# Kernel tuning notes

Measured on AMD Instinct MI355X. Metric: run time of the kernel, lower is better.

The kernel has to match this reference:

```python
import jax, jax.numpy as jnp
from jax import lax

D_MODEL = 2048
BATCH = 4
SEQ = 2048
DEPTH = 1
DEC_BATCH = 128
DEC_SEQ = 8

MIX_WIDTH = D_MODEL
C_CONV = MIX_WIDTH // 2
CONV_WIDTH = 31
RWKV_HEAD_DIM = 64
RWKV_WIDTH = MIX_WIDTH - C_CONV
RWKV_HEADS = RWKV_WIDTH // RWKV_HEAD_DIM
DECAY_LORA = 96
A_LORA = 96
GATE_LORA = 256
N_RWKV_COLS = 3 * RWKV_WIDTH + DECAY_LORA + A_LORA + GATE_LORA
N_IN_COLS = 2 * C_CONV + N_RWKV_COLS
N_MEM = 256
XA_HEADS = 4
XA_HEAD_DIM = D_MODEL // XA_HEADS
D_FF = 11 * D_MODEL // 4
FFN_CONV_WIDTH = 3
RMS_EPS = 1e-6
LN_EPS = 1e-5
GN_EPS = 64e-5


def rms_norm(x, g):
    xf = x.astype(jnp.float32)
    y = xf * lax.rsqrt(jnp.mean(xf * xf, axis=-1, keepdims=True) + RMS_EPS)
    return (y * g.astype(jnp.float32)).astype(x.dtype)


def layer_norm(x, g, b):
    xf = x.astype(jnp.float32)
    mu = jnp.mean(xf, axis=-1, keepdims=True)
    var = jnp.mean(jnp.square(xf - mu), axis=-1, keepdims=True)
    y = (xf - mu) * lax.rsqrt(var + LN_EPS) * g.astype(jnp.float32) + b.astype(jnp.float32)
    return y.astype(x.dtype)


def causal_dwconv(u, past, w, bias):
    k = w.shape[0]
    t = u.shape[1]
    full = jnp.concatenate([past.astype(u.dtype), u], axis=1)
    wf = w.astype(jnp.float32)
    acc = bias.astype(jnp.float32)
    for j in range(k):
        acc = acc + full[:, j:j + t].astype(jnp.float32) * wf[j]
    return acc.astype(u.dtype), full[:, t:]


def wkv_step(S, inp):
    r, w, k, v, a, b = inp
    sa = jnp.einsum('bhij,bhj->bhi', S, a)
    S = S * w[:, :, None, :] + sa[..., None] * b[:, :, None, :] + v[..., None] * k[:, :, None, :]
    y = jnp.einsum('bhij,bhj->bhi', S, r)
    return S, y


def rwkv7_mix(xs, wkv, p):
    f32 = jnp.float32
    b_, t_ = xs.shape[:2]
    W = RWKV_WIDTH
    heads = lambda z: z.reshape(b_, t_, RWKV_HEADS, RWKV_HEAD_DIM)
    r = xs[..., :W].astype(f32)
    k = xs[..., W:2 * W].astype(f32)
    v = xs[..., 2 * W:3 * W].astype(f32)
    o = 3 * W
    wd = xs[..., o:o + DECAY_LORA]
    ad = xs[..., o + DECAY_LORA:o + DECAY_LORA + A_LORA]
    gd = xs[..., o + DECAY_LORA + A_LORA:]
    w_log = -jax.nn.softplus(-(p['w0'] + jnp.tanh(wd) @ p['w_lora']).astype(f32)) - 0.5
    decay = jnp.exp(-jnp.exp(w_log))
    a = jax.nn.sigmoid((p['a0'] + ad @ p['a_lora']).astype(f32))
    g = (jax.nn.sigmoid(gd) @ p['g_lora']).astype(f32)
    kk = heads(k * p['k_k'].astype(f32))
    kk = kk / jnp.maximum(jnp.sqrt(jnp.sum(kk * kk, axis=-1, keepdims=True)), 1e-12)
    k = k * (1.0 + (a - 1.0) * p['k_a'].astype(f32))
    rh, kh, vh, ah = heads(r), heads(k), heads(v), heads(a)
    seq = tuple(jnp.moveaxis(z, 1, 0) for z in (rh, heads(decay), kh, vh, -kk, kk * ah))
    S_new, ys = lax.scan(wkv_step, wkv.astype(f32), seq)
    y = jnp.moveaxis(ys, 0, 1)
    mu = jnp.mean(y, axis=-1, keepdims=True)
    var = jnp.mean(jnp.square(y - mu), axis=-1, keepdims=True)
    yn = ((y - mu) * lax.rsqrt(var + GN_EPS)).reshape(b_, t_, W)
    yn = yn * p['ln_x_g'].astype(f32) + p['ln_x_b'].astype(f32)
    bonus = jnp.sum(rh * kh * heads(jnp.broadcast_to(p['r_k'].astype(f32), r.shape)), axis=-1, keepdims=True) * vh
    out = (yn + bonus.reshape(b_, t_, W)) * g
    return out.astype(xs.dtype), S_new


def memory_kv(mem, p):
    b_ = mem.shape[0]
    m = rms_norm(mem, p['norm_mem'])
    k = (m @ p['w_k']).reshape(b_, N_MEM, XA_HEADS, XA_HEAD_DIM)
    v = (m @ p['w_v']).reshape(b_, N_MEM, XA_HEADS, XA_HEAD_DIM)
    return k, v


def trunk_layer(x, mem_k, mem_v, conv_buf, shift, wkv, ffn_buf, p):
    b_, t_ = x.shape[:2]
    h = rms_norm(x, p['norm_mix_pre'])
    proj = h @ p['w_in']
    glu = proj[..., :C_CONV] * jax.nn.sigmoid(proj[..., C_CONV:2 * C_CONV])
    cv, new_conv = causal_dwconv(glu, conv_buf, p['conv_dw'], p['conv_dw_b'])
    cv = jax.nn.silu(layer_norm(cv, p['conv_ln_g'], p['conv_ln_b']))
    pr = proj[..., 2 * C_CONV:]
    prev = jnp.concatenate([shift[:, None].astype(pr.dtype), pr[:, :-1]], axis=1)
    xs = pr + (prev - pr) * p['rwkv_mu']
    new_shift = pr[:, -1]
    rw, new_wkv = rwkv7_mix(xs, wkv, p)
    mix = jnp.concatenate([cv, rw.astype(cv.dtype)], axis=-1) @ p['w_out']
    x = x + rms_norm(mix, p['norm_mix_post'])
    h = rms_norm(x, p['norm_xa_pre'])
    q = (h @ p['w_q']).reshape(b_, t_, XA_HEADS, XA_HEAD_DIM)
    s = jnp.einsum('bthd,bmhd->bhtm', q, mem_k.astype(q.dtype)).astype(jnp.float32) * (XA_HEAD_DIM ** -0.5)
    attn = jax.nn.softmax(s, axis=-1).astype(x.dtype)
    o = jnp.einsum('bhtm,bmhd->bthd', attn, mem_v.astype(x.dtype)).reshape(b_, t_, XA_HEADS * XA_HEAD_DIM)
    x = x + rms_norm(o @ p['w_o'], p['norm_xa_post'])
    h = rms_norm(x, p['norm_ffn_pre'])
    up = h @ p['w_up']
    uc, new_ffn = causal_dwconv(up, ffn_buf, p['ffn_dw'], p['ffn_dw_b'])
    act = jax.nn.silu(uc[..., :D_FF]) * uc[..., D_FF:]
    x = x + rms_norm(act @ p['w_down'], p['norm_ffn_post'])
    return x, new_conv, new_shift, new_wkv, new_ffn


def setup_inputs(seed: int = 0) -> dict:
    key = jax.random.key(seed)
    ks = iter(jax.random.split(key, 64))
    nrm = lambda shape, s=1.0: jax.random.normal(next(ks), shape, jnp.float32) * s
    gain = lambda n: 1.0 + nrm((DEPTH, n), 0.05)
    L = DEPTH
    return {
        'x_prompt': nrm((BATCH, SEQ, D_MODEL)),
        'x_sample': nrm((DEC_BATCH, DEC_SEQ, D_MODEL)),
        'cache_mem_k': nrm((L, DEC_BATCH, N_MEM, XA_HEADS, XA_HEAD_DIM)),
        'cache_mem_v': nrm((L, DEC_BATCH, N_MEM, XA_HEADS, XA_HEAD_DIM)),
        'state_conv': nrm((L, DEC_BATCH, CONV_WIDTH - 1, C_CONV), 0.5),
        'state_shift': nrm((L, DEC_BATCH, N_RWKV_COLS)),
        'state_wkv': nrm((L, DEC_BATCH, RWKV_HEADS, RWKV_HEAD_DIM, RWKV_HEAD_DIM), 0.1),
        'state_ffn': nrm((L, DEC_BATCH, FFN_CONV_WIDTH - 1, 2 * D_FF)),
        'mem_prompt': nrm((BATCH, N_MEM, D_MODEL)),
        'norm_mix_pre': gain(D_MODEL),
        'w_in': nrm((L, D_MODEL, N_IN_COLS), D_MODEL ** -0.5),
        'conv_dw': nrm((L, CONV_WIDTH, C_CONV), CONV_WIDTH ** -0.5),
        'conv_dw_b': nrm((L, C_CONV), 0.02),
        'conv_ln_g': gain(C_CONV),
        'conv_ln_b': nrm((L, C_CONV), 0.02),
        'rwkv_mu': jax.random.uniform(next(ks), (L, N_RWKV_COLS), jnp.float32),
        'w0': jax.random.uniform(next(ks), (L, RWKV_WIDTH), jnp.float32, -6.0, 1.0),
        'w_lora': nrm((L, DECAY_LORA, RWKV_WIDTH), 0.1 * DECAY_LORA ** -0.5),
        'a0': nrm((L, RWKV_WIDTH), 0.1),
        'a_lora': nrm((L, A_LORA, RWKV_WIDTH), 0.1 * A_LORA ** -0.5),
        'g_lora': nrm((L, GATE_LORA, RWKV_WIDTH), GATE_LORA ** -0.5),
        'k_k': 0.85 + nrm((L, RWKV_WIDTH), 0.05),
        'k_a': 1.0 + nrm((L, RWKV_WIDTH), 0.05),
        'r_k': nrm((L, RWKV_WIDTH), 0.1),
        'ln_x_g': gain(RWKV_WIDTH),
        'ln_x_b': nrm((L, RWKV_WIDTH), 0.02),
        'w_out': nrm((L, MIX_WIDTH, D_MODEL), MIX_WIDTH ** -0.5),
        'norm_mix_post': gain(D_MODEL),
        'norm_xa_pre': gain(D_MODEL),
        'norm_mem': gain(D_MODEL),
        'w_q': nrm((L, D_MODEL, XA_HEADS * XA_HEAD_DIM), D_MODEL ** -0.5),
        'w_k': nrm((L, D_MODEL, XA_HEADS * XA_HEAD_DIM), D_MODEL ** -0.5),
        'w_v': nrm((L, D_MODEL, XA_HEADS * XA_HEAD_DIM), D_MODEL ** -0.5),
        'w_o': nrm((L, XA_HEADS * XA_HEAD_DIM, D_MODEL), (XA_HEADS * XA_HEAD_DIM) ** -0.5),
        'norm_xa_post': gain(D_MODEL),
        'norm_ffn_pre': gain(D_MODEL),
        'w_up': nrm((L, D_MODEL, 2 * D_FF), D_MODEL ** -0.5),
        'ffn_dw': nrm((L, FFN_CONV_WIDTH, 2 * D_FF), FFN_CONV_WIDTH ** -0.5),
        'ffn_dw_b': nrm((L, 2 * D_FF), 0.02),
        'w_down': nrm((L, D_FF, D_MODEL), D_FF ** -0.5),
        'norm_ffn_post': gain(D_MODEL),
    }


def reference(x_prompt, x_sample, cache_mem_k, cache_mem_v, state_conv, state_shift, state_wkv, state_ffn,
              mem_prompt, norm_mix_pre, w_in, conv_dw, conv_dw_b, conv_ln_g, conv_ln_b, rwkv_mu, w0, w_lora,
              a0, a_lora, g_lora, k_k, k_a, r_k, ln_x_g, ln_x_b, w_out, norm_mix_post, norm_xa_pre, norm_mem,
              w_q, w_k, w_v, w_o, norm_xa_post, norm_ffn_pre, w_up, ffn_dw, ffn_dw_b, w_down, norm_ffn_post):
    bp = x_prompt.shape[0]
    dt = x_prompt.dtype
    yp, ys = x_prompt, x_sample
    conv_p, conv_s, shift_p, shift_s, wkv_p, wkv_s, ffn_p, ffn_s, memk_p, memv_p = ([] for _ in range(10))
    for l in range(DEPTH):
        p = {'norm_mix_pre': norm_mix_pre[l], 'w_in': w_in[l], 'conv_dw': conv_dw[l], 'conv_dw_b': conv_dw_b[l],
             'conv_ln_g': conv_ln_g[l], 'conv_ln_b': conv_ln_b[l], 'rwkv_mu': rwkv_mu[l], 'w0': w0[l],
             'w_lora': w_lora[l], 'a0': a0[l], 'a_lora': a_lora[l], 'g_lora': g_lora[l], 'k_k': k_k[l],
             'k_a': k_a[l], 'r_k': r_k[l], 'ln_x_g': ln_x_g[l], 'ln_x_b': ln_x_b[l], 'w_out': w_out[l],
             'norm_mix_post': norm_mix_post[l], 'norm_xa_pre': norm_xa_pre[l], 'norm_mem': norm_mem[l],
             'w_q': w_q[l], 'w_k': w_k[l], 'w_v': w_v[l], 'w_o': w_o[l], 'norm_xa_post': norm_xa_post[l],
             'norm_ffn_pre': norm_ffn_pre[l], 'w_up': w_up[l], 'ffn_dw': ffn_dw[l], 'ffn_dw_b': ffn_dw_b[l],
             'w_down': w_down[l], 'norm_ffn_post': norm_ffn_post[l]}
        mk, mv = memory_kv(mem_prompt, p)
        yp, c1, s1, w1, f1 = trunk_layer(
            yp, mk, mv,
            jnp.zeros((bp, CONV_WIDTH - 1, C_CONV), dt),
            jnp.zeros((bp, N_RWKV_COLS), dt),
            jnp.zeros((bp, RWKV_HEADS, RWKV_HEAD_DIM, RWKV_HEAD_DIM), jnp.float32),
            jnp.zeros((bp, FFN_CONV_WIDTH - 1, 2 * D_FF), dt), p)
        ys, c2, s2, w2, f2 = trunk_layer(ys, cache_mem_k[l], cache_mem_v[l], state_conv[l], state_shift[l],
                                         state_wkv[l], state_ffn[l], p)
        conv_p.append(c1); conv_s.append(c2); shift_p.append(s1); shift_s.append(s2)
        wkv_p.append(w1); wkv_s.append(w2); ffn_p.append(f1); ffn_s.append(f2)
        memk_p.append(mk); memv_p.append(mv)
    return (yp, ys, jnp.stack(conv_p), jnp.stack(conv_s), jnp.stack(shift_p), jnp.stack(shift_s),
            jnp.stack(wkv_p), jnp.stack(wkv_s), jnp.stack(ffn_p), jnp.stack(ffn_s),
            jnp.stack(memk_p), jnp.stack(memv_p))
```

## Files before the change

kernel.hip:

```cpp
#include <hip/hip_runtime.h>
#include <hip/hip_cooperative_groups.h>
#include <cstdio>
#include <cstdint>
namespace cg = cooperative_groups;
constexpr int D = 2048, MP = 8192, MS = 1024, M = MP + MS, SEQ = 2048, TS = 8, NBP = 4, NBS = 128;
constexpr int CC = 1024, CW = 31, RW = 1024, RH = 16, HD = 64;
constexpr int NRC = 3520, NRCP = 3584, NINP = 5632;
constexpr int NMEM = 256, XH = 4, XD = 512, DFF = 5632, DFF2 = 11264;
namespace pg8 {
#define PG8_LAS __attribute__((address_space(3)))
typedef unsigned short bf16_t;
typedef short bf16x8 __attribute__((ext_vector_type(8)));
typedef float f32x4 __attribute__((ext_vector_type(4)));
typedef unsigned u32x4 __attribute__((ext_vector_type(4)));
constexpr int BM = 256, BK = 64, HALF = 128, HTB = HALF * BK * 2  , STAGE_BYTES = 8 * HTB, NXCD = 8, WGM = 8;

__host__ __device__ __forceinline__ int lds_byte(int r, int c) { const int st = (r >> 4) * 2 + (c >> 5), rr = r & 15, cc = c & 31, ob = rr * 64 + cc * 2; return st * 1024 + (ob ^ (((ob >> 9) & 1) << 5)); }
__host__ __device__ __forceinline__ void stage_rc(int b, int& R, int& C) { const int st = b / 1024, sb = b % 1024, swz = sb ^ (((sb >> 9) & 1) << 5); R = (st >> 1) * 16 + swz / 64; C = (st & 1) * 32 + (swz % 64) / 2; }
__host__ __device__ __forceinline__ int perm32(int rho) { const int n = rho >> 4, i = rho & 15; return 8 * (i >> 2) + 4 * n + (i & 3); }

struct Unit { int pm, pn, ks; };
struct Gemm { const bf16_t* A; const bf16_t* Bt; int M, N, K, ld; };

struct StaticOrder {
// ... 798 lines not shown
    unsigned char* ws = wsbase(P);
    const int b = chain >> 4, h = chain & 15, m0 = MP + 8 * b;
    const bf16* ub = (const bf16*)(ws + WS_SI) + (size_t)m0 * RW + h * 64; constexpr size_t SBS = SB_STRIDE / 2;
    const float* uw = (const float*)(ws + WS_SW) + (size_t)m0 * RW + h * 64;
    float* Y = (float*)(ws + WS_Y);
    const int rowl = C.lane >> 4, cl = C.lane & 15, irow = half * 32 + C.wave * 4 + rowl, lo = 4 * cl;
    const f32x4 s4 = *(const f32x4*)(swkv + ((size_t)chain * 64 + irow) * 64 + 4 * cl);
    f32x2 S01 = (f32x2){s4[0], s4[1]}, S23 = (f32x2){s4[2], s4[3]};
    float yk = 0.f;
#pragma unroll 4
    for (int t = 0; t < 8; ++t) {
        const bf16* ut = ub + t * RW;
        const f32x4 r4 = ld_bf4(ut + 0 * SBS + lo), k4 = ld_bf4(ut + 1 * SBS + lo), a4 = ld_bf4(ut + 3 * SBS + lo), b4 = ld_bf4(ut + 4 * SBS + lo);
        const f32x4 w4 = *(const f32x4*)(uw + t * RW + lo); const float v = bflo((unsigned)(ut + 2 * SBS)[irow]);
        float y; SCAN_STEP(S01, S23, r4, w4, k4, a4, b4, v, y);
        yk = (cl == t) ? y : yk;
    }
    if (cl < 8) Y[(size_t)(m0 + cl) * RW + h * 64 + irow] = yk;
    *(f32x4*)(P.out + O_WS + ((size_t)chain * 64 + irow) * 64 + 4 * cl) = (f32x4){S01[0], S01[1], S23[0], S23[1]};
}

__device__ __forceinline__ void post_row(const Params& P, int row, int lane) {
    unsigned char* ws = wsbase(P);
    const float* Y = (const float*)(ws + WS_Y) + (size_t)row * RW + 16 * lane;
    const bf16* V = (const bf16*)(ws + WS_SI) + 2 * (SB_STRIDE / 2) + (size_t)row * RW + 16 * lane;
    const bf16* G = (const bf16*)(ws + WS_G) + (size_t)row * RW + 16 * lane;
    const float bon = ((const float*)(ws + WS_BON))[(size_t)row * RH + (lane >> 2)];
    float y[16], s = 0.f;
#pragma unroll
    for (int q = 0; q < 4; ++q) { const f32x4 t = *(const f32x4*)(Y + 4 * q); y[4 * q] = t[0]; y[4 * q + 1] = t[1]; y[4 * q + 2] = t[2]; y[4 * q + 3] = t[3]; s += (t[0] + t[1]) + (t[2] + t[3]); }
    s += __shfl_xor(s, 1); s += __shfl_xor(s, 2);
    const float mu = s * (1.0f / 64.0f); float q2 = 0.f;
#pragma unroll
    for (int e = 0; e < 16; ++e) { y[e] -= mu; q2 += y[e] * y[e]; }
    q2 += __shfl_xor(q2, 1); q2 += __shfl_xor(q2, 2);
    const float rstd = rsqrtf(q2 * (1.0f / 64.0f) + 64e-5f);
    const float* lg = inp(P, I_LNXG) + 16 * lane; const float* lb = inp(P, I_LNXB) + 16 * lane;
    unsigned o[8];
#pragma unroll
    for (int q = 0; q < 4; ++q) { const f32x4 g4 = *(const f32x4*)(lg + 4 * q), b4 = *(const f32x4*)(lb + 4 * q), v4 = ld_bf4(V + 4 * q), gg = ld_bf4(G + 4 * q);
        float r[4];
#pragma unroll
        for (int e = 0; e < 4; ++e) r[e] = (y[4 * q + e] * rstd * g4[e] + b4[e] + bon * v4[e]) * gg[e];
        o[2 * q] = pk2(r[0], r[1]); o[2 * q + 1] = pk2(r[2], r[3]); }
    bf16* dst = (bf16*)(ws + WS_A2) + (size_t)row * D + 1024 + 16 * lane;
    *(v4u*)dst = (v4u){o[0], o[1], o[2], o[3]}; *(v4u*)(dst + 8) = (v4u){o[4], o[5], o[6], o[7]};
}

__device__ __forceinline__ void rowpass(const float* xa, const float* __restrict__ mix, int nslab, const float* __restrict__ g1, float* xo,
                                        const float* __restrict__ g2, bf16* __restrict__ hb, int lane) {
    f32x4 mv[8]; float s = 0.f;
#pragma unroll
    for (int j = 0; j < 8; ++j) { mv[j] = *(const f32x4*)(mix + 4 * (lane + 64 * j));
        for (int sl = 1; sl < nslab; ++sl) mv[j] += *(const f32x4*)(mix + sl * SLAB_F + 4 * (lane + 64 * j));
        s += (mv[j][0] * mv[j][0] + mv[j][1] * mv[j][1]) + (mv[j][2] * mv[j][2] + mv[j][3] * mv[j][3]); }
    const float r = rsqrtf(wave_sum(s) * (1.0f / 2048.0f) + 1e-6f);
    float s2 = 0.f;
#pragma unroll
    for (int j = 0; j < 8; ++j) { const f32x4 a = *(const f32x4*)(xa + 4 * (lane + 64 * j)), gg = *(const f32x4*)(g1 + 4 * (lane + 64 * j));
        mv[j] = a + mv[j] * r * gg; *(f32x4*)(xo + 4 * (lane + 64 * j)) = mv[j];
        s2 += (mv[j][0] * mv[j][0] + mv[j][1] * mv[j][1]) + (mv[j][2] * mv[j][2] + mv[j][3] * mv[j][3]); }
    if (hb) {
        const float r2 = rsqrtf(wave_sum(s2) * (1.0f / 2048.0f) + 1e-6f);
#pragma unroll
        for (int j = 0; j < 8; ++j) { const f32x4 gg = *(const f32x4*)(g2 + 4 * (lane + 64 * j));
            v2u o; o.x = pk2(mv[j][0] * r2 * gg[0], mv[j][1] * r2 * gg[1]); o.y = pk2(mv[j][2] * r2 * gg[2], mv[j][3] * r2 * gg[3]);
            *(v2u*)(hb + 4 * (lane + 64 * j)) = o; }
    }
}
__device__ __forceinline__ void attn_prompt_task(const Params& P, const Ctx& C, LAS unsigned char* lds, int b, int h, int qt) {
    unsigned char* ws = wsbase(P);
    const bf16* Qg = (const bf16*)(ws + WS_Q); const bf16* Kg = (const bf16*)(ws + WS_KB); const bf16* VTg = (const bf16*)(ws + WS_VT);
    bf16* Og = (bf16*)(ws + WS_O);
    const int fr = C.lane & 15, fq = C.lane >> 4;
    const int qrow = b * SEQ + qt * 128 + C.wave * 16 + fr;
    constexpr int BUFB = 33792;
    bf16x8 Qf[16];
#pragma unroll
    for (int s = 0; s < 16; ++s) Qf[s] = *(const bf16x8*)(Qg + (size_t)qrow * D + h * XD + 32 * s + 8 * fq);
    f32x4 accS[16];
#pragma unroll
    for (int nt = 0; nt < 16; ++nt) accS[nt] = (f32x4){0.f, 0.f, 0.f, 0.f};
    v4u stg[4];
#define ATT_GLOAD(c_) do { if ((c_) < 8) { _Pragma("unroll") for (int i = 0; i < 4; ++i) { const int idx = C.tid + i * NT, key = idx >> 3, ch = idx & 7; \
            stg[i] = *(const v4u*)(Kg + (size_t)(b * NMEM + key) * D + h * XD + (c_) * 64 + ch * 8); } } \
        else { _Pragma("unroll") for (int i = 0; i < 4; ++i) { const int idx = C.tid + i * NT, dd = idx >> 5, ch = idx & 31; \
            stg[i] = *(const v4u*)(VTg + ((size_t)((b * XH + h) * XD + ((c_) - 8) * 64 + dd)) * NMEM + ch * 8); } } } while (0)
#define ATT_SWRITE(c_) do { LAS unsigned char* sbuf = lds + ((c_) & 1) * BUFB; if ((c_) < 8) { _Pragma("unroll") for (int i = 0; i < 4; ++i) { const int idx = C.tid + i * NT, key = idx >> 3, ch = idx & 7; \
            *(LAS v4u*)(sbuf + key * 128 + ((ch ^ (key & 7)) * 16)) = stg[i]; } } \
        else { _Pragma("unroll") for (int i = 0; i < 4; ++i) { const int idx = C.tid + i * NT, dd = idx >> 5, ch = idx & 31; \
            *(LAS v4u*)(sbuf + dd * 528 + ch * 16) = stg[i]; } } } while (0)
    ATT_GLOAD(0); ATT_SWRITE(0); __syncthreads();
    bf16x8 Pf[8];
#pragma unroll
    for (int c = 0; c < 8; ++c) {
        ATT_GLOAD(c + 1);
        const LAS unsigned char* sbuf = lds + (c & 1) * BUFB;
#pragma unroll
        for (int ss = 0; ss < 2; ++ss)
#pragma unroll
            for (int nt = 0; nt < 16; ++nt) {
                const int key = 16 * nt + fr, ch = ss * 4 + fq;
                const bf16x8 kf = *(const LAS bf16x8*)(sbuf + key * 128 + ((ch ^ (key & 7)) * 16));
                accS[nt] = __builtin_amdgcn_mfma_f32_16x16x32_bf16(kf, Qf[2 * c + ss], accS[nt], 0, 0, 0);
            }
        if (c == 7) {
            float mx = -3.0e38f;
#pragma unroll
            for (int nt = 0; nt < 16; ++nt) mx = fmaxf(mx, fmaxf(fmaxf(accS[nt][0], accS[nt][1]), fmaxf(accS[nt][2], accS[nt][3])));
            mx = fmaxf(mx, __shfl_xor(mx, 16)); mx = fmaxf(mx, __shfl_xor(mx, 32));
            float sum = 0.f;
#pragma unroll
            for (int nt = 0; nt < 16; ++nt) {
#pragma unroll
                for (int e = 0; e < 4; ++e) { const float p = exp2f(accS[nt][e] - mx); accS[nt][e] = p; sum += p; } }
            sum += __shfl_xor(sum, 16); sum += __shfl_xor(sum, 32);
            const float inv = 1.0f / sum;
#pragma unroll
            for (int s = 0; s < 8; ++s) { v4u o; o.x = pk2(accS[2 * s][0] * inv, accS[2 * s][1] * inv); o.y = pk2(accS[2 * s][2] * inv, accS[2 * s][3] * inv);
                o.z = pk2(accS[2 * s + 1][0] * inv, accS[2 * s + 1][1] * inv); o.w = pk2(accS[2 * s + 1][2] * inv, accS[2 * s + 1][3] * inv); Pf[s] = __builtin_bit_cast(bf16x8, o); }
        }
        ATT_SWRITE(c + 1);
        __syncthreads();
    }
    for (int c = 8; c < 16; ++c) {
        if (c + 1 < 16) ATT_GLOAD(c + 1);
        const LAS unsigned char* sbuf = lds + (c & 1) * BUFB;
        const int dv = c - 8;
        f32x4 accO[4];
#pragma unroll
        for (int nd = 0; nd < 4; ++nd) accO[nd] = (f32x4){0.f, 0.f, 0.f, 0.f};
#pragma unroll
        for (int s = 0; s < 8; ++s)
#pragma unroll
            for (int nd = 0; nd < 4; ++nd) {
                const LAS unsigned char* rp = sbuf + (nd * 16 + fr) * 528 + (32 * s + 4 * fq) * 2;
                const v2u lo = *(const LAS v2u*)rp, hi = *(const LAS v2u*)(rp + 32);
                const bf16x8 vf = __builtin_bit_cast(bf16x8, ((v4u){lo.x, lo.y, hi.x, hi.y}));
                accO[nd] = __builtin_amdgcn_mfma_f32_16x16x32_bf16(vf, Pf[s], accO[nd], 0, 0, 0);
            }
#pragma unroll
        for (int nd = 0; nd < 4; ++nd) { v2u o; o.x = pk2(accO[nd][0], accO[nd][1]); o.y = pk2(accO[nd][2], accO[nd][3]);
            *(v2u*)(Og + (size_t)qrow * D + h * XD + dv * 64 + nd * 16 + 4 * fq) = o; }
        if (c + 1 < 16) ATT_SWRITE(c + 1);
        __syncthreads();
    }
#undef ATT_GLOAD
#undef ATT_SWRITE
}
__device__ __forceinline__ void attn_sample_task(const Params& P, const Ctx& C, LAS unsigned char* lds, int b, int h) {
    unsigned char* ws = wsbase(P);
    bf16* Og = (bf16*)(ws + WS_O);
    const float* CK = inp(P, I_CK); const float* CV = inp(P, I_CV);
    LAS float* sS = (LAS float*)lds;
    LAS float* sP = (LAS float*)(lds + 8192);
    const int row0 = MP + 8 * b;
    float qv[8][8];
#pragma unroll
    for (int q = 0; q < 8; ++q) { const float* qp = (const float*)(ws + WS_SLAB) + (size_t)(8 * b + q) * D + h * XD;
        f32x4 a = *(const f32x4*)(qp + 4 * C.lane), c2 = *(const f32x4*)(qp + 256 + 4 * C.lane);
        for (int sl = 1; sl < 8; ++sl) { a += *(const f32x4*)(qp + sl * SLAB_F + 4 * C.lane); c2 += *(const f32x4*)(qp + sl * SLAB_F + 256 + 4 * C.lane); }
        a *= 0.06375871479f; c2 *= 0.06375871479f;
        qv[q][0] = a[0]; qv[q][1] = a[1]; qv[q][2] = a[2]; qv[q][3] = a[3]; qv[q][4] = c2[0]; qv[q][5] = c2[1]; qv[q][6] = c2[2]; qv[q][7] = c2[3]; }
    for (int k0 = 0; k0 < 32; k0 += 4) {
        f32x4 ka[4], kb2[4];
#pragma unroll
        for (int u = 0; u < 4; ++u) { const float* kp = CK + ((size_t)(b * NMEM + C.wave * 32 + k0 + u) * XH + h) * XD; ka[u] = *(const f32x4*)(kp + 4 * C.lane); kb2[u] = *(const f32x4*)(kp + 256 + 4 * C.lane); }
#pragma unroll
        for (int u = 0; u < 4; ++u) {
            float part[8];
#pragma unroll
            for (int q = 0; q < 8; ++q) part[q] = (qv[q][0] * ka[u][0] + qv[q][1] * ka[u][1]) + (qv[q][2] * ka[u][2] + qv[q][3] * ka[u][3]) + (qv[q][4] * kb2[u][0] + qv[q][5] * kb2[u][1]) + (qv[q][6] * kb2[u][2] + qv[q][7] * kb2[u][3]);
#pragma unroll
            for (int q = 0; q < 8; ++q) part[q] = wave_sum(part[q]);
            if (C.lane == 0) {
#pragma unroll
                for (int q = 0; q < 8; ++q) sS[q * 256 + C.wave * 32 + k0 + u] = part[q]; }
        }
    }
    __syncthreads();
    {
        const int q = C.wave; const f32x4 s4 = *(const LAS f32x4*)(sS + q * 256 + 4 * C.lane);
        const float mx = wave_max(fmaxf(fmaxf(s4[0], s4[1]), fmaxf(s4[2], s4[3])));
        const float p0 = exp2f(s4[0] - mx), p1 = exp2f(s4[1] - mx), p2 = exp2f(s4[2] - mx), p3 = exp2f(s4[3] - mx);
        const float inv = 1.0f / wave_sum((p0 + p1) + (p2 + p3));
        sP[(4 * C.lane + 0) * 8 + q] = p0 * inv; sP[(4 * C.lane + 1) * 8 + q] = p1 * inv; sP[(4 * C.lane + 2) * 8 + q] = p2 * inv; sP[(4 * C.lane + 3) * 8 + q] = p3 * inv;
    }
    __syncthreads();
    float acc[8];
#pragma unroll
    for (int q = 0; q < 8; ++q) acc[q] = 0.f;
    const int d = C.wave * 64 + C.lane;
    for (int k0 = 0; k0 < 256; k0 += 8) {
        float vv[8];
#pragma unroll
        for (int u = 0; u < 8; ++u) vv[u] = CV[((size_t)(b * NMEM + k0 + u) * XH + h) * XD + d];
#pragma unroll
        for (int u = 0; u < 8; ++u) { const f32x4 pa = *(const LAS f32x4*)(sP + (k0 + u) * 8), pb = *(const LAS f32x4*)(sP + (k0 + u) * 8 + 4);
            acc[0] += pa[0] * vv[u]; acc[1] += pa[1] * vv[u]; acc[2] += pa[2] * vv[u]; acc[3] += pa[3] * vv[u];
            acc[4] += pb[0] * vv[u]; acc[5] += pb[1] * vv[u]; acc[6] += pb[2] * vv[u]; acc[7] += pb[3] * vv[u]; }
    }
#pragma unroll
    for (int q = 0; q < 8; ++q) Og[(size_t)(row0 + q) * D + h * XD + d] = (bf16)f2bf(acc[q]);
    __syncthreads();
}

__device__ __forceinline__ void unpack8(const v4u u, float (&x)[8]) { x[0] = bflo(u.x); x[1] = bfhi(u.x); x[2] = bflo(u.y); x[3] = bfhi(u.y); x[4] = bflo(u.z); x[5] = bfhi(u.z); x[6] = bflo(u.w); x[7] = bfhi(u.w); }
__device__ __forceinline__ void ffn_conv_act(const Params& P, const Ctx& C) {
    unsigned char* ws = wsbase(P);
    const bf16* UP = (const bf16*)(ws + WS_UP); bf16* ACT = (bf16*)(ws + WS_ACT);
    const float* FW = inp(P, I_FDW); const float* FB = inp(P, I_FDWB); const float* SF = inp(P, I_SFFN);
    constexpr int NG = DFF / 8;
    constexpr int NRUN = 256 + 128;
    for (int it = C.bid * NT + C.tid; it < NRUN * NG; it += C.G * NT) {
        const int run = it / NG, c = (it - run * NG) * 8;
        int row0, nrow, sb = -1, t0;
        if (run < 256) { row0 = run * 32; nrow = 32; t0 = row0 & (SEQ - 1); } else { sb = run - 256; row0 = MP + 8 * sb; nrow = 8; t0 = 0; }
        float w[2][3][8], bs[2][8];
#pragma unroll
        for (int hf = 0; hf < 2; ++hf) {
#pragma unroll
            for (int j = 0; j < 3; ++j) { const f32x4 a = *(const f32x4*)(FW + j * DFF2 + hf * DFF + c), b2 = *(const f32x4*)(FW + j * DFF2 + hf * DFF + c + 4);
                w[hf][j][0] = a[0]; w[hf][j][1] = a[1]; w[hf][j][2] = a[2]; w[hf][j][3] = a[3]; w[hf][j][4] = b2[0]; w[hf][j][5] = b2[1]; w[hf][j][6] = b2[2]; w[hf][j][7] = b2[3]; }
            const f32x4 a = *(const f32x4*)(FB + hf * DFF + c), b2 = *(const f32x4*)(FB + hf * DFF + c + 4);
            bs[hf][0] = a[0]; bs[hf][1] = a[1]; bs[hf][2] = a[2]; bs[hf][3] = a[3]; bs[hf][4] = b2[0]; bs[hf][5] = b2[1]; bs[hf][6] = b2[2]; bs[hf][7] = b2[3];
        }
        float xm2[2][8], xm1[2][8];
#pragma unroll
        for (int hf = 0; hf < 2; ++hf) {
            if (sb >= 0) { const float* s = SF + (size_t)sb * 2 * DFF2 + hf * DFF + c;
                const f32x4 a = *(const f32x4*)s, b2 = *(const f32x4*)(s + 4), a1 = *(const f32x4*)(s + DFF2), b1 = *(const f32x4*)(s + DFF2 + 4);
                xm2[hf][0] = a[0]; xm2[hf][1] = a[1]; xm2[hf][2] = a[2]; xm2[hf][3] = a[3]; xm2[hf][4] = b2[0]; xm2[hf][5] = b2[1]; xm2[hf][6] = b2[2]; xm2[hf][7] = b2[3];
                xm1[hf][0] = a1[0]; xm1[hf][1] = a1[1]; xm1[hf][2] = a1[2]; xm1[hf][3] = a1[3]; xm1[hf][4] = b1[0]; xm1[hf][5] = b1[1]; xm1[hf][6] = b1[2]; xm1[hf][7] = b1[3]; }
            else if (t0 > 0) { unpack8(*(const v4u*)(UP + (size_t)(row0 - 2) * DFF2 + hf * DFF + c), xm2[hf]); unpack8(*(const v4u*)(UP + (size_t)(row0 - 1) * DFF2 + hf * DFF + c), xm1[hf]); }
            else {
#pragma unroll
                for (int e = 0; e < 8; ++e) { xm2[hf][e] = 0.f; xm1[hf][e] = 0.f; } }
        }
        for (int r0 = 0; r0 < nrow; r0 += 4) {
            v4u u[4][2];
#pragma unroll
            for (int i = 0; i < 4; ++i) { u[i][0] = *(const v4u*)(UP + (size_t)(row0 + r0 + i) * DFF2 + c); u[i][1] = *(const v4u*)(UP + (size_t)(row0 + r0 + i) * DFF2 + DFF + c); }
#pragma unroll
            for (int i = 0; i < 4; ++i) {
                float x[2][8], uc[2][8];
                unpack8(u[i][0], x[0]); unpack8(u[i][1], x[1]);
#pragma unroll
                for (int hf = 0; hf < 2; ++hf)
#pragma unroll
                    for (int e = 0; e < 8; ++e) { uc[hf][e] = bs[hf][e] + w[hf][0][e] * xm2[hf][e] + w[hf][1][e] * xm1[hf][e] + w[hf][2][e] * x[hf][e]; xm2[hf][e] = xm1[hf][e]; xm1[hf][e] = x[hf][e]; }
                float a[8];
#pragma unroll
                for (int e = 0; e < 8; ++e) a[e] = uc[0][e] * sigm(uc[0][e]) * uc[1][e];
                v4u o; o.x = pk2(a[0], a[1]); o.y = pk2(a[2], a[3]); o.z = pk2(a[4], a[5]); o.w = pk2(a[6], a[7]);
                *(v4u*)(ACT + (size_t)(row0 + r0 + i) * DFF + c) = o;
            }
        }
    }
}

template <bool COOP>
__global__ void __launch_bounds__(NT, 2) mega(Params P) {
    extern __shared__ __attribute__((aligned(16))) unsigned char lds_raw[];
    LAS unsigned char* lds = (LAS unsigned char*)lds_raw;
    Ctx C0; C0.tid = threadIdx.x; C0.lane = C0.tid & 63; C0.wave = __builtin_amdgcn_readfirstlane(C0.tid >> 6); C0.bid = blockIdx.x; C0.G = gridDim.x;
    C0.gw = C0.bid * 8 + C0.wave; C0.NGW = C0.G * 8;
    const int lo = P.ph_lo, hi = P.ph_hi;
    if (threadIdx.x < 4) ((LAS unsigned*)(lds + MISC_OFF))[threadIdx.x] = 0u;
    __syncthreads();
    XcdBarrier xbar; xbar.bar = nullptr; xbar.x = 0; xbar.st = nullptr;
    if constexpr (COOP) xbar = xcd_barrier_post((unsigned*)P.ws, (volatile LAS unsigned*)(lds + MISC_OFF));
#ifndef MK_ONLY
#define MK_ONLY -1
#endif
#define IN(k) ((MK_ONLY < 0 || MK_ONLY == (k)) && lo <= (k) && (k) < hi)
#define PH_CTX() Ctx C = C0; unsigned char* ws = wsbase(P); (void)ws; asm volatile("" : "+v"(C.tid), "+v"(C.lane), "+s"(C.wave), "+s"(C.gw), "+s"(C.bid))
#ifndef MK_REPMASK
#define MK_REPMASK 0
#endif
#define NREP(k) (((MK_REPMASK >> (k)) & 1) ? 2 : 1)
#define SEAM(k) do { if constexpr (COOP) { if (IN(k) && IN((k) + 1)) { if ((k) == 0) cg::this_grid().sync(); else xcd_barrier(xbar); } } } while (0)

    for (int rep_ = 0; rep_ < NREP(0); ++rep_) if (IN(0)) { PH_CTX(); p0_prologue(P, C, lds); __syncthreads(); }
    SEAM(0);
    for (int rep_ = 0; rep_ < NREP(1); ++rep_) if (IN(1)) { PH_CTX();
        { pg8::Gemm g{(const pg8::bf16_t*)(ws + WS_HB), (const pg8::bf16_t*)(ws + WS_WIN), M, NINP, D, D}; pg8::StaticOrder S; S.init(M, NINP, C.G, C.bid);
          pg8::EpiIn E{(pg8::bf16_t*)(ws + WS_GLU), (pg8::bf16_t*)(ws + WS_PR), P.out + O_CP, P.out + O_CS, P.out + O_SP, P.out + O_SS};
          pg8::gemm_phase<pg8::EpiIn, pg8::StaticOrder, PG8_ALIGN, PG8_SP2>(lds, g, S, E); }
        { pg8::Gemm g{(const pg8::bf16_t*)(ws + WS_MB), (const pg8::bf16_t*)(ws + WS_WKV), 1024, 4096, D, D}; pg8::StaticOrder S; S.init(1024, 4096, C.G, (C.bid + C.G - 24) % C.G);
          pg8::EpiKV E{P.out + O_MK, P.out + O_MV, (pg8::bf16_t*)(ws + WS_KB), (pg8::bf16_t*)(ws + WS_VT)};
          pg8::gemm_phase<pg8::EpiKV, pg8::StaticOrder, PG8_ALIGN, PG8_SP2>(lds, g, S, E); }
    }
    SEAM(1);
    for (int rep_ = 0; rep_ < NREP(2); ++rep_) if (IN(2)) { PH_CTX();
        {   int cs = C.bid, cst = C.G, cn = (640 - C.bid + C.G - 1) / C.G;
            if (C.G == 256) { if (C.bid < 112) { cst = 112; cn = 4; } else { cs = 448 + (C.bid - 112); cst = 144; cn = (cs + 144 < 640) ? 2 : 1; } }
            SUBREP(0) for (int i = 0; i < cn; ++i) { const int tk = cs + i * cst;
                if (tk < 512) { const int b = tk >> 7, r0 = (tk & 127) * 16; conv_task<16>(P, C, lds, b * SEQ + r0, r0, -1); }
                else { const int sb = tk - 512; conv_task<8>(P, C, lds, MP + 8 * sb, 0, sb); } } }
        SUBREP(1) for (int tk = (C.G == 256 ? C.bid - 112 : C.bid); tk < 144; tk += C.G) if (tk >= 0) prep_task<8>(P, C, lds, tk >> 1, (tk & 1) * 8);
    }
    SEAM(2);
    for (int rep_ = 0; rep_ < NREP(3); ++rep_) if (IN(3)) { PH_CTX();
        const float* swkv = inp(P, I_SWKV);
        SUBREP(2) for (int tk = C.bid; tk < 256; tk += C.G) scan_prompt(P, C, lds, tk >> 2, tk & 3, C.G == 256 && sr_ == 0);
        { const int nsw = C.G * 4, per = (SEQ / TC + 2) / 5; const int done_upto = (C.G == 256 ? nsw * per : 0);
          for (int it = done_upto + C.gw; it < NDEF; it += C.NGW) { const DefItem di = def_item(P, ws, it); transpose_item(di.W, di.K, di.N, di.WT, di.kb, di.jb, C.lane, MapId()); } }
        SUBREP(3) for (int tk = C.bid; tk < 4096; tk += C.G) scan_sample(P, C, swkv, tk >> 1, tk & 1);
    }
    SEAM(3);
    for (int rep_ = 0; rep_ < NREP(4); ++rep_) if (IN(4)) { PH_CTX(); for (int m = C.gw; m < M; m += C.NGW) post_row(P, m, C.lane); }
    SEAM(4);
    for (int rep_ = 0; rep_ < NREP(5); ++rep_) if (IN(5)) { PH_CTX();
        { pg8::Gemm g{(const pg8::bf16_t*)(ws + WS_A2), (const pg8::bf16_t*)(ws + WS_WOUT), MP, D, D, D}; pg8::StaticOrder S; S.init(MP, D, C.G, C.bid);
          pg8::EpiF32 E{(float*)(ws + WS_MIX), D, 0}; pg8::gemm_phase<pg8::EpiF32, pg8::StaticOrder, PG8_ALIGN, PG8_SP2>(lds, g, S, E); }
        { pg8::Gemm g{(const pg8::bf16_t*)(ws + WS_A2) + (size_t)MP * D, (const pg8::bf16_t*)(ws + WS_WOUT), MS, D, D / 8, D}; pg8::SplitOrder S; S.init(MS, D, 8, C.G, C.bid);
          pg8::EpiF32 E{(float*)(ws + WS_SLAB), D, SLAB_F}; pg8::gemm_phase<pg8::EpiF32, pg8::SplitOrder, PG8_ALIGN, PG8_SP2>(lds, g, S, E); } }
    SEAM(5);
    for (int rep_ = 0; rep_ < NREP(6); ++rep_) if (IN(6)) { PH_CTX(); const float* xp = inp(P, I_XP); const float* xs = inp(P, I_XS); const float* g1 = inp(P, I_NMIXPOST); const float* g2 = inp(P, I_NXAPRE);
        for (int m = C.gw; m < M; m += C.NGW) { const float* xr = m < MP ? xp + (size_t)m * D : xs + (size_t)(m - MP) * D;
        const float* mx = m < MP ? (const float*)(ws + WS_MIX) + (size_t)m * D : (const float*)(ws + WS_SLAB) + (size_t)(m - MP) * D;
        rowpass(xr, mx, m < MP ? 1 : 8, g1, (float*)(ws + WS_X1) + (size_t)m * D, g2, (bf16*)(ws + WS_HB) + (size_t)m * D, C.lane); } }
    SEAM(6);
    for (int rep_ = 0; rep_ < NREP(7); ++rep_) if (IN(7)) { PH_CTX();
        { pg8::Gemm g{(const pg8::bf16_t*)(ws + WS_HB), (const pg8::bf16_t*)(ws + WS_WQ), MP, D, D, D}; pg8::StaticOrder S; S.init(MP, D, C.G, C.bid);
          pg8::EpiBf16S E{(pg8::bf16_t*)(ws + WS_Q), D, 0.06375871479f  , nullptr};
          pg8::gemm_phase<pg8::EpiBf16S, pg8::StaticOrder, PG8_ALIGN, PG8_SP2>(lds, g, S, E); }
        { pg8::Gemm g{(const pg8::bf16_t*)(ws + WS_HB) + (size_t)MP * D, (const pg8::bf16_t*)(ws + WS_WQ), MS, D, D / 8, D}; pg8::SplitOrder S; S.init(MS, D, 8, C.G, C.bid);
          pg8::EpiF32 E{(float*)(ws + WS_SLAB), D, SLAB_F}; pg8::gemm_phase<pg8::EpiF32, pg8::SplitOrder, PG8_ALIGN, PG8_SP2>(lds, g, S, E); } }
    SEAM(7);
    for (int rep_ = 0; rep_ < NREP(8); ++rep_) if (IN(8)) { PH_CTX();
        SUBREP(4) for (int tk = C.bid; tk < 256; tk += C.G) attn_prompt_task(P, C, lds, tk >> 6, (tk >> 4) & 3, tk & 15);
        SUBREP(5) for (int tk = C.bid; tk < 512; tk += C.G) attn_sample_task(P, C, lds, tk >> 2, tk & 3);
    }
    SEAM(8);
    for (int rep_ = 0; rep_ < NREP(9); ++rep_) if (IN(9)) { PH_CTX();
        { pg8::Gemm g{(const pg8::bf16_t*)(ws + WS_O), (const pg8::bf16_t*)(ws + WS_WO), MP, D, D, D}; pg8::StaticOrder S; S.init(MP, D, C.G, C.bid);
          pg8::EpiF32 E{(float*)(ws + WS_MIX), D, 0}; pg8::gemm_phase<pg8::EpiF32, pg8::StaticOrder, PG8_ALIGN, PG8_SP2>(lds, g, S, E); }
        { pg8::Gemm g{(const pg8::bf16_t*)(ws + WS_O) + (size_t)MP * D, (const pg8::bf16_t*)(ws + WS_WO), MS, D, D / 8, D}; pg8::SplitOrder S; S.init(MS, D, 8, C.G, C.bid);
          pg8::EpiF32 E{(float*)(ws + WS_SLAB), D, SLAB_F}; pg8::gemm_phase<pg8::EpiF32, pg8::SplitOrder, PG8_ALIGN, PG8_SP2>(lds, g, S, E); } }
    SEAM(9);
    for (int rep_ = 0; rep_ < NREP(10); ++rep_) if (IN(10)) { PH_CTX(); const float* g1 = inp(P, I_NXAPOST); const float* g2 = inp(P, I_NFFNPRE);
        for (int m = C.gw; m < M; m += C.NGW) { float* x1 = (float*)(ws + WS_X1) + (size_t)m * D;
        const float* mx = m < MP ? (const float*)(ws + WS_MIX) + (size_t)m * D : (const float*)(ws + WS_SLAB) + (size_t)(m - MP) * D;
        rowpass(x1, mx, m < MP ? 1 : 8, g1, x1, g2, (bf16*)(ws + WS_HB) + (size_t)m * D, C.lane); } }
    SEAM(10);
    for (int rep_ = 0; rep_ < NREP(11); ++rep_) if (IN(11)) { PH_CTX(); pg8::Gemm g{(const pg8::bf16_t*)(ws + WS_HB), (const pg8::bf16_t*)(ws + WS_WUP), M, DFF2, D, D}; pg8::StaticOrder S; S.init(M, DFF2, C.G, C.bid);
        pg8::EpiBf16S E{(pg8::bf16_t*)(ws + WS_UP), DFF2, 1.0f, P.out + O_FP};
        pg8::gemm_phase<pg8::EpiBf16S, pg8::StaticOrder, PG8_ALIGN, PG8_SP2>(lds, g, S, E); }
    SEAM(11);
    for (int rep_ = 0; rep_ < NREP(12); ++rep_) if (IN(12)) { PH_CTX(); ffn_conv_act(P, C); }
    SEAM(12);
    for (int rep_ = 0; rep_ < NREP(13); ++rep_) if (IN(13)) { PH_CTX();
        { pg8::Gemm g{(const pg8::bf16_t*)(ws + WS_ACT), (const pg8::bf16_t*)(ws + WS_WDN), MP, D, DFF, DFF}; pg8::StaticOrder S; S.init(MP, D, C.G, C.bid);
          pg8::EpiF32 E{(float*)(ws + WS_MIX), D, 0}; pg8::gemm_phase<pg8::EpiF32, pg8::StaticOrder, PG8_ALIGN, PG8_SP2>(lds, g, S, E); }
        { pg8::Gemm g{(const pg8::bf16_t*)(ws + WS_ACT) + (size_t)MP * DFF, (const pg8::bf16_t*)(ws + WS_WDN), MS, D, DFF / 4, DFF}; pg8::SplitOrder S; S.init(MS, D, 4, C.G, (C.bid + 128) % C.G);
// ... 42 lines not shown
```

Baseline: 2.092 ms.

## Use MFMA for decode cross-attention scores and split PV across waves

The decode cross-attention task now stages the summed Q slab in LDS, converts Q and the fp32 memory keys to bf16, and computes QK^T with 16x16x32 MFMA instead of per-key wave reductions. The PV product now gives each wave a quarter of the keys and half the head dimension with vectorised non-temporal loads, then reduces the partials through LDS before writing packed bf16 outputs. This targets the shuffle-reduction and scalar-load cost of the old decode attention path. In exchange it uses more LDS, adds an extra barrier, and rounds Q and K to bf16 for the scores.

Result: faster. 2.037 ms (-2.6%).

```diff
diff --git a/kernel.hip b/kernel.hip
--- a/kernel.hip
+++ b/kernel.hip
@@ -974,30 +974,41 @@
     unsigned char* ws = wsbase(P);
     bf16* Og = (bf16*)(ws + WS_O);
     const float* CK = inp(P, I_CK); const float* CV = inp(P, I_CV);
-    LAS float* sS = (LAS float*)lds;
-    LAS float* sP = (LAS float*)(lds + 8192);
-    const int row0 = MP + 8 * b;
-    float qv[8][8];
-#pragma unroll
-    for (int q = 0; q < 8; ++q) { const float* qp = (const float*)(ws + WS_SLAB) + (size_t)(8 * b + q) * D + h * XD;
-        f32x4 a = *(const f32x4*)(qp + 4 * C.lane), c2 = *(const f32x4*)(qp + 256 + 4 * C.lane);
-        for (int sl = 1; sl < 8; ++sl) { a += *(const f32x4*)(qp + sl * SLAB_F + 4 * C.lane); c2 += *(const f32x4*)(qp + sl * SLAB_F + 256 + 4 * C.lane); }
-        a *= 0.06375871479f; c2 *= 0.06375871479f;
-        qv[q][0] = a[0]; qv[q][1] = a[1]; qv[q][2] = a[2]; qv[q][3] = a[3]; qv[q][4] = c2[0]; qv[q][5] = c2[1]; qv[q][6] = c2[2]; qv[q][7] = c2[3]; }
-    for (int k0 = 0; k0 < 32; k0 += 4) {
-        f32x4 ka[4], kb2[4];
-#pragma unroll
-        for (int u = 0; u < 4; ++u) { const float* kp = CK + ((size_t)(b * NMEM + C.wave * 32 + k0 + u) * XH + h) * XD; ka[u] = *(const f32x4*)(kp + 4 * C.lane); kb2[u] = *(const f32x4*)(kp + 256 + 4 * C.lane); }
-#pragma unroll
-        for (int u = 0; u < 4; ++u) {
-            float part[8];
-#pragma unroll
-            for (int q = 0; q < 8; ++q) part[q] = (qv[q][0] * ka[u][0] + qv[q][1] * ka[u][1]) + (qv[q][2] * ka[u][2] + qv[q][3] * ka[u][3]) + (qv[q][4] * kb2[u][0] + qv[q][5] * kb2[u][1]) + (qv[q][6] * kb2[u][2] + qv[q][7] * kb2[u][3]);
-#pragma unroll
-            for (int q = 0; q < 8; ++q) part[q] = wave_sum(part[q]);
-            if (C.lane == 0) {
-#pragma unroll
-                for (int q = 0; q < 8; ++q) sS[q * 256 + C.wave * 32 + k0 + u] = part[q]; }
+    LAS float* sQ = (LAS float*)lds;
+    LAS float* sS = (LAS float*)(lds + 16384);
+    LAS float* sP = (LAS float*)(lds + 24576);
+    LAS float* sO = (LAS float*)(lds + 32768);
+    const int row0 = MP + 8 * b, fr = C.lane & 15, fq = C.lane >> 4;
+#pragma unroll
+    for (int j = 0; j < 2; ++j) { const int i4 = C.tid + NT * j, q = i4 >> 7, d4 = i4 & 127;
+        const float* qp = (const float*)(ws + WS_SLAB) + (size_t)(8 * b + q) * D + h * XD + 4 * d4;
+        f32x4 a = *(const f32x4*)qp;
+#pragma unroll
+        for (int sl = 1; sl < 8; ++sl) a += *(const f32x4*)(qp + sl * SLAB_F);
+        *(LAS f32x4*)(sQ + q * 512 + 4 * d4) = a * 0.06375871479f; }
+    __syncthreads();
+    {
+        bf16x8 Qf[16];
+#pragma unroll
+        for (int s = 0; s < 16; ++s) { const LAS float* qs = sQ + (fr & 7) * 512 + 32 * s + 8 * fq; const f32x4 x0 = *(const LAS f32x4*)qs, x1 = *(const LAS f32x4*)(qs + 4);
+            v4u o; o.x = pk2(x0[0], x0[1]); o.y = pk2(x0[2], x0[3]); o.z = pk2(x1[0], x1[1]); o.w = pk2(x1[2], x1[3]); Qf[s] = __builtin_bit_cast(bf16x8, o); }
+#pragma unroll
+        for (int nt = 0; nt < 2; ++nt) {
+            const int key = 32 * C.wave + 16 * nt + fr;
+            const float* kp = CK + ((size_t)(b * NMEM + key) * XH + h) * XD + 8 * fq;
+            f32x4 acc = (f32x4){0.f, 0.f, 0.f, 0.f};
+#pragma unroll
+            for (int s8 = 0; s8 < 2; ++s8) {
+                f32x4 k0[8], k1[8];
+#pragma unroll
+                for (int s = 0; s < 8; ++s) { k0[s] = __builtin_nontemporal_load((const f32x4*)(kp + 32 * (8 * s8 + s))); k1[s] = __builtin_nontemporal_load((const f32x4*)(kp + 32 * (8 * s8 + s) + 4)); }
+#pragma unroll
+                for (int s = 0; s < 8; ++s) { v4u o; o.x = pk2(k0[s][0], k0[s][1]); o.y = pk2(k0[s][2], k0[s][3]); o.z = pk2(k1[s][0], k1[s][1]); o.w = pk2(k1[s][2], k1[s][3]);
+                    acc = __builtin_amdgcn_mfma_f32_16x16x32_bf16(__builtin_bit_cast(bf16x8, o), Qf[8 * s8 + s], acc, 0, 0, 0); }
+            }
+            if (fr < 8) {
+#pragma unroll
+                for (int e = 0; e < 4; ++e) sS[fr * 256 + 32 * C.wave + 16 * nt + 4 * fq + e] = acc[e]; }
         }
     }
     __syncthreads();
@@ -1009,21 +1020,33 @@
         sP[(4 * C.lane + 0) * 8 + q] = p0 * inv; sP[(4 * C.lane + 1) * 8 + q] = p1 * inv; sP[(4 * C.lane + 2) * 8 + q] = p2 * inv; sP[(4 * C.lane + 3) * 8 + q] = p3 * inv;
     }
     __syncthreads();
-    float acc[8];
-#pragma unroll
-    for (int q = 0; q < 8; ++q) acc[q] = 0.f;
-    const int d = C.wave * 64 + C.lane;
-    for (int k0 = 0; k0 < 256; k0 += 8) {
-        float vv[8];
-#pragma unroll
-        for (int u = 0; u < 8; ++u) vv[u] = CV[((size_t)(b * NMEM + k0 + u) * XH + h) * XD + d];
-#pragma unroll
-        for (int u = 0; u < 8; ++u) { const f32x4 pa = *(const LAS f32x4*)(sP + (k0 + u) * 8), pb = *(const LAS f32x4*)(sP + (k0 + u) * 8 + 4);
-            acc[0] += pa[0] * vv[u]; acc[1] += pa[1] * vv[u]; acc[2] += pa[2] * vv[u]; acc[3] += pa[3] * vv[u];
-            acc[4] += pb[0] * vv[u]; acc[5] += pb[1] * vv[u]; acc[6] += pb[2] * vv[u]; acc[7] += pb[3] * vv[u]; }
-    }
-#pragma unroll
-    for (int q = 0; q < 8; ++q) Og[(size_t)(row0 + q) * D + h * XD + d] = (bf16)f2bf(acc[q]);
+    {
+        const int dh = C.wave & 1, kq = C.wave >> 1;
+        f32x4 acc[8];
+#pragma unroll
+        for (int q = 0; q < 8; ++q) acc[q] = (f32x4){0.f, 0.f, 0.f, 0.f};
+        const float* vp = CV + ((size_t)(b * NMEM + 64 * kq) * XH + h) * XD + 256 * dh + 4 * C.lane;
+        for (int k0 = 0; k0 < 64; k0 += 8) {
+            f32x4 vv[8];
+#pragma unroll
+            for (int u = 0; u < 8; ++u) vv[u] = __builtin_nontemporal_load((const f32x4*)(vp + (size_t)(k0 + u) * (XH * XD)));
+#pragma unroll
+            for (int u = 0; u < 8; ++u) { const f32x4 pa = *(const LAS f32x4*)(sP + (64 * kq + k0 + u) * 8), pb = *(const LAS f32x4*)(sP + (64 * kq + k0 + u) * 8 + 4);
+                acc[0] += vv[u] * pa[0]; acc[1] += vv[u] * pa[1]; acc[2] += vv[u] * pa[2]; acc[3] += vv[u] * pa[3];
+                acc[4] += vv[u] * pb[0]; acc[5] += vv[u] * pb[1]; acc[6] += vv[u] * pb[2]; acc[7] += vv[u] * pb[3]; }
+        }
+#pragma unroll
+        for (int q = 0; q < 8; ++q) *(LAS f32x4*)(sO + C.wave * 2048 + q * 256 + 4 * C.lane) = acc[q];
+    }
+    __syncthreads();
+    {
+        const int q = C.tid >> 6, d8 = (C.tid & 63) * 8, dh = d8 >> 8, dl = d8 & 255;
+        f32x4 a = (f32x4){0.f, 0.f, 0.f, 0.f}, c2 = a;
+#pragma unroll
+        for (int kq = 0; kq < 4; ++kq) { const LAS float* sp = sO + (kq * 2 + dh) * 2048 + q * 256 + dl; a += *(const LAS f32x4*)sp; c2 += *(const LAS f32x4*)(sp + 4); }
+        v4u o; o.x = pk2(a[0], a[1]); o.y = pk2(a[2], a[3]); o.z = pk2(c2[0], c2[1]); o.w = pk2(c2[2], c2[3]);
+        *(v4u*)(Og + (size_t)(row0 + q) * D + h * XD + d8) = o;
+    }
     __syncthreads();
 }
 
```
